# Optimization experiments

Measured on AMD Instinct MI355X. Metric: run time of the kernel, lower is better.

## Reference

```python
"""One layer of a chunk-causal hybrid streaming-encoder trunk (post-norm, DeepNorm scaling).

Inputs:
  x : (BATCH, SEQ, D_MODEL) float32 residual stream (assumed normalised embeddings)
  p : (DEPTH, BATCH, SEQ, 256) float32 per-layer input embeddings
  plus all learned parameters (leading DEPTH axis for per-layer tensors).
Output: (BATCH, SEQ, D_MODEL).

Per layer l:
  h = x @ W_in                              single combined input projection, columns split into
                                            [sgu u | sgu v | hgrn q | hgrn f | hgrn i | hgrn out-gate | merge gate A | merge gate B]
  A: chunked spatial gating unit (gMLP):    u * (W_s v + b) in 128-position blocks, 8 groups, W_s block-lower-triangular on 64-frame chunks
  B: HGRN2 recurrence (8 heads, 128x128 state), chunkwise over 64-frame chunks, lower-bounded forget gate
  merge: m = sig(gA) * (yA @ W_A) + sig(gB) * (yB @ W_B);  x <- LN(alpha x + m @ W_o)
  channel mixer: W_down( gelu(causal_dwconv3(x W_gate)) * (x W_val) )
  per-layer embedding: e = sig(x W_pg) * (p[l] W_pp)
  x <- LN(alpha x + ffn + e)
"""
import jax, jax.numpy as jnp
from jax import lax

D_MODEL = 1024
BATCH = 8
SEQ = 4096
DEPTH = 1

CHUNK = 64
SGU_BLOCK = 128
SGU_WIDTH = 1024
SGU_GROUPS = 8
SGU_GROUP_DIM = SGU_WIDTH // SGU_GROUPS
HGRN_WIDTH = 1024
HGRN_EXPAND = 128
HGRN_HEADS = HGRN_WIDTH // HGRN_EXPAND
N_BRANCH = 2
D_FF = 2816
CONV_WIDTH = 3
PLE_DIM = 256
LN_EPS = 1e-5
RMS_EPS = 1e-6
ALPHA = (2 * DEPTH) ** 0.25
BETA = (8 * DEPTH) ** -0.25
IN_COLS = 2 * SGU_WIDTH + 4 * HGRN_WIDTH + N_BRANCH * D_MODEL


def layer_norm(x, g, b):
    xf = x.astype(jnp.float32)
    mu = jnp.mean(xf, axis=-1, keepdims=True)
    var = jnp.mean(jnp.square(xf - mu), axis=-1, keepdims=True)
    return ((xf - mu) * lax.rsqrt(var + LN_EPS)).astype(x.dtype) * g + b


def sgu_mixer(u, v, w_s, b_s, g_v, b_v):
    """Spatial gating: u * (W_s v + b) inside 128-position blocks.
    u, v: (B, T, SGU_WIDTH); w_s: (G, 128, 128) [t, s]; b_s: (G, 128)."""
    bsz, t_len, _ = u.shape
    n_blk = t_len // SGU_BLOCK
    v = layer_norm(v, g_v, b_v).reshape(bsz, n_blk, SGU_BLOCK, SGU_GROUPS, SGU_GROUP_DIM)
    chunk_id = jnp.arange(SGU_BLOCK) // CHUNK
    mask = chunk_id[:, None] >= chunk_id[None, :]
    w = jnp.where(mask[None], w_s, jnp.zeros((), w_s.dtype))
    mixed = jnp.einsum('gts,bnsgc->bntgc', w, v) + b_s.T[None, None, :, :, None]
    return u * mixed.reshape(bsz, t_len, SGU_WIDTH)


def hgrn2_mixer(q, f_pre, i_in, og, lb, g_norm):
    """HGRN2: S_t = diag(f_t) S_{t-1} + (1 - f_t) i_t^T, o_t = S_t^T q_t, chunkwise.
    q, f_pre, i_in, og: (B, T, HGRN_WIDTH); lb: (HGRN_WIDTH,) lower bound."""
    bsz, t_len, _ = q.shape
    n_chunk = t_len // CHUNK
    f32 = jnp.float32
    qf = jax.nn.silu(q.astype(f32))
    f = lb + (1.0 - lb) * jax.nn.sigmoid(f_pre.astype(f32))
    kf = 1.0 - f
    logf = jnp.log(f)

    def to_chunks(z):
        return z.reshape(bsz, n_chunk, CHUNK, HGRN_HEADS, HGRN_EXPAND).transpose(1, 0, 3, 2, 4)

    qc, kc, ic = to_chunks(qf), to_chunks(kf), to_chunks(i_in.astype(f32))
    cc = jnp.cumsum(to_chunks(logf), axis=3)
    tri = jnp.tril(jnp.ones((CHUNK, CHUNK), dtype=bool))

    def step(state, inp):
        qk, kk, ik, ck = inp
        diff = ck[:, :, :, None, :] - ck[:, :, None, :, :]
        decay = jnp.exp(jnp.where(tri[None, None, :, :, None], diff, -jnp.inf))
        attn = jnp.einsum('bhte,bhse,bhtse->bhts', qk, kk, decay)
        o = (jnp.einsum('bhts,bhsv->bhtv', attn, ik)
             + jnp.einsum('bhte,bhev->bhtv', qk * jnp.exp(ck), state))
        c_last = ck[:, :, -1:, :]
        state = (jnp.exp(c_last[:, :, 0, :])[..., None] * state
                 + jnp.einsum('bhse,bhsv->bhev', kk * jnp.exp(c_last - ck), ik))
        return state, o

    s0 = jnp.zeros((bsz, HGRN_HEADS, HGRN_EXPAND, HGRN_EXPAND), f32)
    _, o = lax.scan(step, s0, (qc, kc, ic, cc))
    o = o.transpose(1, 0, 3, 2, 4).reshape(bsz, t_len, HGRN_HEADS, HGRN_EXPAND)
    o = o * lax.rsqrt(jnp.mean(jnp.square(o), axis=-1, keepdims=True) + RMS_EPS)
    o = o.reshape(bsz, t_len, HGRN_WIDTH).astype(q.dtype) * g_norm
    return o * jax.nn.silu(og)


def causal_dwconv(x, w, b):
    """Depthwise causal conv over positions. x: (B,T,C); w: (CONV_WIDTH, C); b: (C,)."""
    y = lax.conv_general_dilated(
        x, w[:, None, :], window_strides=(1,), padding=[(CONV_WIDTH - 1, 0)],
        dimension_numbers=('NWC', 'WIO', 'NWC'), feature_group_count=x.shape[-1])
    return y + b


def conv_ffn(x, w_up, conv_w, conv_b, w_down):
    h = x @ w_up
    gate, val = h[..., :D_FF], h[..., D_FF:]
    gate = causal_dwconv(gate, conv_w, conv_b)
    return (jax.nn.gelu(gate) * val) @ w_down


def setup_inputs(seed: int = 0) -> dict:
    key = jax.random.key(seed)
    ks = jax.random.split(key, 24)
    n = lambda k, s, sc: jax.random.normal(k, s, jnp.float32) * sc
    L, D = DEPTH, D_MODEL
    return {
        "x": n(ks[0], (BATCH, SEQ, D), 1.0),
        "p": n(ks[1], (L, BATCH, SEQ, PLE_DIM), 1.0),
        "w_in": n(ks[2], (L, D, IN_COLS), D ** -0.5),
        "sgu_w_s": n(ks[3], (L, SGU_GROUPS, SGU_BLOCK, SGU_BLOCK), SGU_BLOCK ** -0.5),
        "sgu_b_s": 1.0 + n(ks[4], (L, SGU_GROUPS, SGU_BLOCK), 0.02),
        "sgu_norm_g": 1.0 + n(ks[5], (L, SGU_WIDTH), 0.02),
        "sgu_norm_b": n(ks[6], (L, SGU_WIDTH), 0.02),
        "hgrn_lb_logits": n(ks[7], (L + 1, HGRN_WIDTH), 0.1),
        "hgrn_norm_g": 1.0 + n(ks[8], (L, HGRN_WIDTH), 0.02),
        "w_branch": n(ks[9], (L, N_BRANCH, SGU_WIDTH, D), SGU_WIDTH ** -0.5),
        "w_out": n(ks[10], (L, D, D), D ** -0.5 * BETA),
        "ln1_g": 1.0 + n(ks[11], (L, D), 0.02),
        "ln1_b": n(ks[12], (L, D), 0.02),
        "ffn_w_up": n(ks[13], (L, D, 2 * D_FF), D ** -0.5),
        "ffn_conv_w": n(ks[14], (L, CONV_WIDTH, D_FF), CONV_WIDTH ** -0.5),
        "ffn_conv_b": n(ks[15], (L, D_FF), 0.02),
        "ffn_w_down": n(ks[16], (L, D_FF, D), D_FF ** -0.5 * BETA),
        "ln2_g": 1.0 + n(ks[17], (L, D), 0.02),
        "ln2_b": n(ks[18], (L, D), 0.02),
        "ple_w_proj": n(ks[19], (L, PLE_DIM, D), PLE_DIM ** -0.5 * BETA),
        "ple_w_gate": n(ks[20], (L, D, D), D ** -0.5),
    }


def reference(x, p, w_in, sgu_w_s, sgu_b_s, sgu_norm_g, sgu_norm_b, hgrn_lb_logits,
              hgrn_norm_g, w_branch, w_out, ln1_g, ln1_b, ffn_w_up, ffn_conv_w,
              ffn_conv_b, ffn_w_down, ln2_g, ln2_b, ple_w_proj, ple_w_gate):
    splits = [SGU_WIDTH, 2 * SGU_WIDTH,
              2 * SGU_WIDTH + HGRN_WIDTH, 2 * SGU_WIDTH + 2 * HGRN_WIDTH,
              2 * SGU_WIDTH + 3 * HGRN_WIDTH, 2 * SGU_WIDTH + 4 * HGRN_WIDTH,
              2 * SGU_WIDTH + 4 * HGRN_WIDTH + D_MODEL]
    lb_all = jnp.cumsum(jax.nn.softmax(hgrn_lb_logits.astype(jnp.float32), axis=0), axis=0)
    for l in range(DEPTH):
        h = x @ w_in[l]
        u, v, q, f_pre, i_in, og, g_a, g_b = jnp.split(h, splits, axis=-1)
        y_a = sgu_mixer(jax.nn.gelu(u), jax.nn.gelu(v), sgu_w_s[l], sgu_b_s[l],
                        sgu_norm_g[l], sgu_norm_b[l])
        y_b = hgrn2_mixer(q, f_pre, i_in, og, lb_all[l], hgrn_norm_g[l])
        merged = (jax.nn.sigmoid(g_a) * (y_a @ w_branch[l, 0])
                  + jax.nn.sigmoid(g_b) * (y_b @ w_branch[l, 1]))
        x = layer_norm(ALPHA * x + merged @ w_out[l], ln1_g[l], ln1_b[l])
        ffn = conv_ffn(x, ffn_w_up[l], ffn_conv_w[l], ffn_conv_b[l], ffn_w_down[l])
        ple = jax.nn.sigmoid(x @ ple_w_gate[l]) * (p[l] @ ple_w_proj[l])
        x = layer_norm(ALPHA * x + ffn + ple, ln2_g[l], ln2_b[l])
    return x
```

## Files before the change

### kernel.hip

```cpp
#include <hip/hip_runtime.h>
#include <hip/hip_cooperative_groups.h>
#include <cstdio>
#include <cstdint>
namespace cg = cooperative_groups;

#define LAS __attribute__((address_space(3)))
typedef unsigned short bf16_t;
typedef short bf16x8 __attribute__((ext_vector_type(8)));
typedef float f32x4 __attribute__((ext_vector_type(4)));
typedef float f32x2 __attribute__((ext_vector_type(2)));
typedef unsigned u32x4 __attribute__((ext_vector_type(4)));
typedef unsigned u32x2 __attribute__((ext_vector_type(2)));

constexpr int M = 32768, D = 1024, SEQ = 4096, DFF = 2816, PLE = 256;
constexpr float LN_EPS = 1e-5f, RMS_EPS = 1e-6f;
constexpr float ALPHA = 1.189207115002721f;
constexpr int LDS_BYTES = 147456;

constexpr size_t MiB = 1u << 20;
constexpr size_t WS_LB = MiB / 2;
constexpr size_t WS_WIN = 1 * MiB, WS_WA = 17 * MiB, WS_WB = 19 * MiB, WS_WOUT = 21 * MiB, WS_WUP = 23 * MiB, WS_WDN = 34 * MiB, WS_WPG = 40 * MiB, WS_WPP = 42 * MiB;
constexpr size_t WS_DTAB = 43 * MiB;
constexpr size_t WS_XBF = 48 * MiB;
constexpr size_t WS_Q = 112 * MiB;
constexpr size_t WS_LOGF = 176 * MiB;
constexpr size_t WS_I = 240 * MiB;
constexpr size_t WS_OG = 304 * MiB;
constexpr size_t WS_U = 368 * MiB;
constexpr size_t WS_HH = 112 * MiB;
constexpr size_t WS_PBF = 496 * MiB;
constexpr size_t WS_NEED = 512 * MiB;

typedef __bf16 bf16x2_t __attribute__((ext_vector_type(2)));
__device__ __forceinline__ unsigned cvt_pk_bf16(float lo, float hi) { const f32x2 v = {lo, hi}; const bf16x2_t b = __builtin_convertvector(v, bf16x2_t); return __builtin_bit_cast(unsigned, b); }
__device__ __forceinline__ float bf_lo(unsigned w) { return __uint_as_float(w << 16); }
__device__ __forceinline__ float bf_hi(unsigned w) { return __uint_as_float(w & 0xffff0000u); }
__device__ __forceinline__ float bf2f(bf16_t h) { return __uint_as_float((unsigned)h << 16); }
__device__ __forceinline__ unsigned pk_f16(float lo, float hi) { const _Float16 a = (_Float16)lo, b = (_Float16)hi; return (unsigned)__builtin_bit_cast(unsigned short, a) | ((unsigned)__builtin_bit_cast(unsigned short, b) << 16); }
__device__ __forceinline__ float h_lo(unsigned w) { return (float)__builtin_bit_cast(_Float16, (unsigned short)(w & 0xffffu)); }
__device__ __forceinline__ float h_hi(unsigned w) { return (float)__builtin_bit_cast(_Float16, (unsigned short)(w >> 16)); }
__device__ __forceinline__ float sigmoidf_(float x) { return __builtin_amdgcn_rcpf(1.0f + __expf(-x)); }
__device__ __forceinline__ float siluf_(float x) { return x * sigmoidf_(x); }
__device__ __forceinline__ float geluf_(float x) { return x * sigmoidf_(1.5957691216057308f * (x + 0.044715f * x * x * x)); }
__device__ __forceinline__ int lane_id() { int l = (int)__builtin_amdgcn_mbcnt_hi(~0u, __builtin_amdgcn_mbcnt_lo(~0u, 0u)); asm volatile("" : "+v"(l)); return l; }
__device__ __forceinline__ float shfl_xor_l(float v, int o, int l) { return __int_as_float(__builtin_amdgcn_ds_bpermute((l ^ o) << 2, __float_as_int(v))); }
__device__ __forceinline__ float wave_sum(float v) {
    const int l = lane_id();
#pragma unroll
    for (int o = 1; o < 64; o <<= 1) v += shfl_xor_l(v, o, l);
    return v;
}

namespace pg8 {
constexpr int BM = 256, BK = 64, HALF = 128, HTB = HALF * BK * 2, STAGE_BYTES = 8 * HTB, NXCD = 8, WGM = 8;
__host__ __device__ __forceinline__ int lds_byte(int r, int c) { const int st = (r >> 4) * 2 + (c >> 5), rr = r & 15, cc = c & 31, ob = rr * 64 + cc * 2; return st * 1024 + (ob ^ (((ob >> 9) & 1) << 5)); }
__host__ __device__ __forceinline__ void stage_rc(int b, int& R, int& C) { const int st = b / 1024, sb = b % 1024, swz = sb ^ (((sb >> 9) & 1) << 5); R = (st >> 1) * 16 + swz / 64; C = (st & 1) * 32 + (swz % 64) / 2; }
__host__ __device__ __forceinline__ int perm32(int rho) { const int n = rho >> 4, i = rho & 15; return 8 * (i >> 2) + 4 * n + (i & 3); }

struct Unit { int pm, pn; };
struct Gemm { const bf16_t* A; const bf16_t* Bt; int M, N, K, lda; };

struct StaticOrder {
    int nM, nN, nwg, G, c;
    __device__ void init(int M_, int N_, int G_, int c_) { nM = M_ / BM; nN = N_ / BM; nwg = nM * nN; G = G_; c = c_; }
    __device__ bool next(int i, Unit& u) const {
        const long L = (long)i * G + c; if (L >= nwg) return false;
        int wgid = (int)L; { const int q = nwg / NXCD, r = nwg % NXCD, xcd = wgid % NXCD, off = wgid / NXCD; wgid = (xcd < r ? xcd * (q + 1) : r * (q + 1) + (xcd - r) * q) + off; }
        const int nig = WGM * nN, gid = wgid / nig, fm = gid * WGM, gsz = (nM - fm) < WGM ? (nM - fm) : WGM;
        u.pm = fm + ((wgid % nig) % gsz); u.pn = (wgid % nig) / gsz; return true;
    }
};

template <class Epi>
__device__ __forceinline__ void gemm_phase(LAS unsigned char* lds, const Gemm g, const StaticOrder& S, const Epi& E, const int wv) {
    int tid_ = wv * 64 + lane_id(); asm volatile("" : "+v"(tid_));
    const int tid = tid_, wid = __builtin_amdgcn_readfirstlane(tid >> 6), lane = tid & 63, wr = wid >> 2, wc = wid & 3, fr = lane & 15, fq = lane >> 4;
    const int K = g.K, nt = K / BK, lda = g.lda;
    unsigned voffA[2], voffB[2];
#pragma unroll
    for (int i = 0; i < 2; ++i) { int R, C; stage_rc(tid * 16 + i * 8192, R, C); const int Rb = Epi::PERM ? ((R & ~31) + perm32(R & 31)) : R;
        voffA[i] = (unsigned)(R * lda + C) * 2u; voffB[i] = (unsigned)(Rb * K + C) * 2u; }
    const size_t kstep = (size_t)(BK * 2);
// ... 98 lines not shown
            for (int bj = 0; bj < 2; ++bj) { f32x4 v0 = acc[ai][bj][m][0], v1 = acc[ai][bj][m][1];
                asm volatile("; act %c2" : "+v"(v0), "+v"(v1) : "i"(ACT));
                float o[8];
#pragma unroll
                for (int j = 0; j < 4; ++j) { o[j] = act_apply<ACT>(v0[j], lbv[bj][j]); o[4 + j] = act_apply<ACT>(v1[j], lbv[bj][4 + j]); }
                u32x4 w;
                if (ACT == ACT_LOGF) { w.x = pk_f16(o[0], o[1]); w.y = pk_f16(o[2], o[3]); w.z = pk_f16(o[4], o[5]); w.w = pk_f16(o[6], o[7]); }
                else { w.x = cvt_pk_bf16(o[0], o[1]); w.y = cvt_pk_bf16(o[2], o[3]); w.z = cvt_pk_bf16(o[4], o[5]); w.w = cvt_pk_bf16(o[6], o[7]); }
                *(u32x4*)(rowp + bj * HALF) = w; } }
}
struct EpiSec {
    static constexpr bool PERM = true;
    bf16_t* d0; size_t sec_stride; int acts; int ldc, sec_cols; const float* lb;
    __device__ __forceinline__ void operator()(const f32x4 (&acc)[2][2][4][2], const Unit& u, int wr, int wc, int fr, int fq) const {
        { int t_ = lane_id(); asm volatile("" : "+v"(t_)); fr = t_ & 15; fq = (t_ >> 4) & 3; }
        const int colt = u.pn * BM, sec = colt / sec_cols, colin = colt - sec * sec_cols;
        bf16_t* base = d0 + (size_t)sec * sec_stride;
        const int a = (acts >> (4 * sec)) & 15;
        const int row0 = u.pm * BM + wr * 64 + fr, col0 = colin + wc * 32 + 8 * fq;
        if (a == ACT_NONE) epi16_store<ACT_NONE>(acc, base, ldc, row0, col0, lb);
        else if (a == ACT_GELU) epi16_store<ACT_GELU>(acc, base, ldc, row0, col0, lb);
        else if (a == ACT_SILU) epi16_store<ACT_SILU>(acc, base, ldc, row0, col0, lb);
        else if (a == ACT_SIGM) epi16_store<ACT_SIGM>(acc, base, ldc, row0, col0, lb);
        else epi16_store<ACT_LOGF>(acc, base, ldc, row0, col0, lb);
    }
};
enum { MODE_T = 0, MODE_M = 1, MODE_Z = 2, MODE_E = 3, MODE_PLE = 4, MODE_FIN = 5 };
__device__ __forceinline__ f32x4 ld_bf4(const bf16_t* p) { const u32x2 w = *(const u32x2*)p; return (f32x4){bf_lo(w.x), bf_hi(w.x), bf_lo(w.y), bf_hi(w.y)}; }
__device__ __forceinline__ void st_bf4(bf16_t* p, const f32x4 o) { u32x2 w; w.x = cvt_pk_bf16(o[0], o[1]); w.y = cvt_pk_bf16(o[2], o[3]); *(u32x2*)p = w; }
template <int MODE> struct EpiF32 {
    static constexpr bool PERM = false;
    float* out; const float* in; const bf16_t* g; const bf16_t* ib; int ldib; bf16_t* ob; int ldob;
    __device__ __forceinline__ void operator()(const f32x4 (&acc)[2][2][4][2], const Unit& u, int wr, int wc, int fr, int fq) const {
        { int t_ = lane_id(); asm volatile("" : "+v"(t_)); fr = t_ & 15; fq = (t_ >> 4) & 3; }
        const int row0 = u.pm * BM + wr * 64 + fr, col0 = u.pn * BM + wc * 32 + 4 * fq;
#pragma unroll
        for (int ai = 0; ai < 2; ++ai)
#pragma unroll
            for (int m = 0; m < 4; ++m) { const size_t r = (size_t)(row0 + ai * HALF + m * 16);
#pragma unroll
                for (int bj = 0; bj < 2; ++bj)
#pragma unroll
                    for (int n = 0; n < 2; ++n) { const int c = col0 + bj * HALF + n * 16; const f32x4 v = acc[ai][bj][m][n];
                        if (MODE == MODE_T) { st_bf4(ob + r * ldob + c, v * ld_bf4(g + r * 1024 + c)); }
                        else if (MODE == MODE_M) { st_bf4(ob + r * ldob + c, ld_bf4(ib + r * ldib + c) + v * ld_bf4(g + r * 1024 + c)); }
                        else if (MODE == MODE_Z) { const f32x4 xx = *(const f32x4*)(in + r * 1024 + c); st_bf4(ob + r * ldob + c, xx * ALPHA + v); }
                        else if (MODE == MODE_E) { st_bf4(ob + r * ldob + c, v); }
                        else if (MODE == MODE_PLE) { const f32x4 e = ld_bf4(ib + r * ldib + c); st_bf4(ob + r * ldob + c, (f32x4){sigmoidf_(v[0]) * e[0], sigmoidf_(v[1]) * e[1], sigmoidf_(v[2]) * e[2], sigmoidf_(v[3]) * e[3]}); }
                        else { const f32x4 x1 = ld_bf4(g + r * 1024 + c), pl = ld_bf4(ib + r * ldib + c); *(f32x4*)(out + r * 1024 + c) = x1 * ALPHA + pl + v; }
                    }
                asm volatile("" ::: "memory"); }
    }
};
}

__device__ __forceinline__ void p0_transpose_item(const float* W, int K, int N, bf16_t* WT, int row_off, LAS float* scr, int item, int lane) {
    const int nblk = N / 32, kb = item / nblk, nb = item % nblk, k0 = 64 * kb, n0 = 32 * nb;
#pragma unroll 8
    for (int i = 0; i < 32; ++i) { const int kk = 2 * i + (lane >> 5); scr[kk * 33 + (lane & 31)] = W[(size_t)(k0 + kk) * N + n0 + (lane & 31)]; }
    asm volatile("s_waitcnt lgkmcnt(0)" ::: "memory");
    const int c = lane & 7;
#pragma unroll
    for (int j = 0; j < 4; ++j) { const int n = (lane >> 3) + 8 * j; const LAS float* s = scr + (8 * c) * 33 + n;
        u32x4 o; o.x = cvt_pk_bf16(s[0 * 33], s[1 * 33]); o.y = cvt_pk_bf16(s[2 * 33], s[3 * 33]); o.z = cvt_pk_bf16(s[4 * 33], s[5 * 33]); o.w = cvt_pk_bf16(s[6 * 33], s[7 * 33]);
        *(u32x4*)(WT + (size_t)(row_off + n0 + n) * K + k0 + 8 * c) = o; }
    asm volatile("s_waitcnt lgkmcnt(0)" ::: "memory");
}
__device__ __forceinline__ void cvt_f32_bf16(const float* src, bf16_t* dst, size_t nvec, size_t gt, size_t nthreads) {
    size_t i = gt;
    for (; i + 3 * nthreads < nvec; i += 4 * nthreads) { f32x4 a[4], b[4];
#pragma unroll
        for (int u = 0; u < 4; ++u) { a[u] = *(const f32x4*)(src + (i + u * nthreads) * 8); b[u] = *(const f32x4*)(src + (i + u * nthreads) * 8 + 4); }
#pragma unroll
        for (int u = 0; u < 4; ++u) { u32x4 o; o.x = cvt_pk_bf16(a[u][0], a[u][1]); o.y = cvt_pk_bf16(a[u][2], a[u][3]); o.z = cvt_pk_bf16(b[u][0], b[u][1]); o.w = cvt_pk_bf16(b[u][2], b[u][3]); *(u32x4*)(dst + (i + u * nthreads) * 8) = o; } }
    for (; i < nvec; i += nthreads) { const f32x4 a = *(const f32x4*)(src + i * 8), b = *(const f32x4*)(src + i * 8 + 4);
        u32x4 o; o.x = cvt_pk_bf16(a[0], a[1]); o.y = cvt_pk_bf16(a[2], a[3]); o.z = cvt_pk_bf16(b[0], b[1]); o.w = cvt_pk_bf16(b[2], b[3]); *(u32x4*)(dst + i * 8) = o; }
}

__device__ __forceinline__ bf16x8 ldfrag(const LAS bf16_t* base, int row, int ld, int k) { return *(const LAS bf16x8*)(base + row * ld + k); }

__device__ __forceinline__ void hgrn_pass_b2(LAS unsigned char* lds, const _Float16* LOGF, const bf16_t* I, bf16_t* U, float* Dtab, int itemA, int itemB, const int wv) {
    int tid_ = wv * 64 + lane_id(); asm volatile("" : "+v"(tid_)); const int tid = tid_, lane = tid & 63, w = tid >> 6;
    const int e = tid & 127, part = tid >> 7;
    float lf[2][16], cum[2][16]; unsigned short iv[2][16]; float sum[2];
#pragma unroll
    for (int u = 0; u < 2; ++u) { const int item = u ? itemB : itemA; const int c = item & 63, bh = item >> 6, h = bh & 7, b = bh >> 3; const size_t r0 = (size_t)b * SEQ + (size_t)c * 64;
#pragma unroll
        for (int j = 0; j < 16; ++j) { const size_t off = (r0 + 16 * part + j) * 1024 + h * 128 + e; lf[u][j] = (float)LOGF[off]; iv[u][j] = I[off]; } }
#pragma unroll
    for (int u = 0; u < 2; ++u) { LAS bf16_t* kT = (LAS bf16_t*)(lds + u * 38912); LAS bf16_t* iT = kT + 128 * 72; LAS float* tot = (LAS float*)(iT + 128 * 72);
        float s = 0.f;
#pragma unroll
        for (int j = 0; j < 16; ++j) { s += lf[u][j]; cum[u][j] = s; }
        sum[u] = s; tot[part * 128 + e] = s;
        u32x4 w0, w1;
        w0.x = iv[u][0] | ((unsigned)iv[u][1] << 16); w0.y = iv[u][2] | ((unsigned)iv[u][3] << 16); w0.z = iv[u][4] | ((unsigned)iv[u][5] << 16); w0.w = iv[u][6] | ((unsigned)iv[u][7] << 16);
        w1.x = iv[u][8] | ((unsigned)iv[u][9] << 16); w1.y = iv[u][10] | ((unsigned)iv[u][11] << 16); w1.z = iv[u][12] | ((unsigned)iv[u][13] << 16); w1.w = iv[u][14] | ((unsigned)iv[u][15] << 16);
        *(LAS u32x4*)(iT + e * 72 + 16 * part) = w0; *(LAS u32x4*)(iT + e * 72 + 16 * part + 8) = w1; }
    __syncthreads();
#pragma unroll
    for (int u = 0; u < 2; ++u) { const int item = u ? itemB : itemA; LAS bf16_t* kT = (LAS bf16_t*)(lds + u * 38912); LAS bf16_t* iT = kT + 128 * 72; LAS float* tot = (LAS float*)(iT + 128 * 72);
        float off = 0.f, total = 0.f;
#pragma unroll
        for (int p = 0; p < 4; ++p) { const float t = tot[p * 128 + e]; if (p < part) off += t; total += t; }
        float kp[16];
#pragma unroll
// ... 170 lines not shown
            bf16_t* up = UU + (r0 + t) * 1024 + g * 128 + 16 * w + (lane >> 4) * 4;
            const u32x2 uu = *(const u32x2*)up;
            u32x2 o; o.x = cvt_pk_bf16(bf_lo(uu.x) * (acc[0] + bsv), bf_hi(uu.x) * (acc[1] + bsv)); o.y = cvt_pk_bf16(bf_lo(uu.y) * (acc[2] + bsv), bf_hi(uu.y) * (acc[3] + bsv));
            *(u32x2*)up = o; }
        __syncthreads();
    }
}

template <int MODE> __device__ __forceinline__ void ln_row2(float* row0, float* row1, bf16_t* xb0, bf16_t* xb1, const float* g, const float* b, int lane) {
    f32x4* xr0 = (f32x4*)row0 + lane; f32x4* xr1 = (f32x4*)row1 + lane; f32x4 v0[4], v1[4]; float s0 = 0.f, s1 = 0.f;
#pragma unroll
    for (int j = 0; j < 4; ++j) { v0[j] = xr0[64 * j]; v1[j] = xr1[64 * j]; }
#pragma unroll
    for (int j = 0; j < 4; ++j) { s0 += (v0[j][0] + v0[j][1]) + (v0[j][2] + v0[j][3]); s1 += (v1[j][0] + v1[j][1]) + (v1[j][2] + v1[j][3]); }
    const float m0 = wave_sum(s0) * (1.f / 1024.f), m1 = wave_sum(s1) * (1.f / 1024.f); float q0 = 0.f, q1 = 0.f;
#pragma unroll
    for (int j = 0; j < 4; ++j) { v0[j] = v0[j] - m0; v1[j] = v1[j] - m1; q0 += (v0[j][0] * v0[j][0] + v0[j][1] * v0[j][1]) + (v0[j][2] * v0[j][2] + v0[j][3] * v0[j][3]); q1 += (v1[j][0] * v1[j][0] + v1[j][1] * v1[j][1]) + (v1[j][2] * v1[j][2] + v1[j][3] * v1[j][3]); }
    const float r0 = rsqrtf(wave_sum(q0) * (1.f / 1024.f) + LN_EPS), r1 = rsqrtf(wave_sum(q1) * (1.f / 1024.f) + LN_EPS);
#pragma unroll
    for (int j = 0; j < 4; ++j) { const f32x4 gg = *((const f32x4*)g + lane + 64 * j), bb = *((const f32x4*)b + lane + 64 * j); const f32x4 y0 = v0[j] * r0 * gg + bb, y1 = v1[j] * r1 * gg + bb;
        if (MODE == 0) { u32x2 o; o.x = cvt_pk_bf16(y0[0], y0[1]); o.y = cvt_pk_bf16(y0[2], y0[3]); *((u32x2*)xb0 + lane + 64 * j) = o; xr0[64 * j] = y0 * ALPHA;
                         u32x2 p; p.x = cvt_pk_bf16(y1[0], y1[1]); p.y = cvt_pk_bf16(y1[2], y1[3]); *((u32x2*)xb1 + lane + 64 * j) = p; xr1[64 * j] = y1 * ALPHA; }
        else { xr0[64 * j] = y0; xr1[64 * j] = y1; } }
}

__device__ __forceinline__ void ln1_rows_bf16(const bf16_t* z0, const bf16_t* z1, bf16_t* x0, bf16_t* x1, const float* g, const float* b, int lane) {
    float v[2][16];
#pragma unroll
    for (int u = 0; u < 2; ++u) { const bf16_t* zp = (u ? z1 : z0) + lane * 16; const u32x4 a = *(const u32x4*)zp, c = *(const u32x4*)(zp + 8);
        v[u][0] = bf_lo(a.x); v[u][1] = bf_hi(a.x); v[u][2] = bf_lo(a.y); v[u][3] = bf_hi(a.y); v[u][4] = bf_lo(a.z); v[u][5] = bf_hi(a.z); v[u][6] = bf_lo(a.w); v[u][7] = bf_hi(a.w);
        v[u][8] = bf_lo(c.x); v[u][9] = bf_hi(c.x); v[u][10] = bf_lo(c.y); v[u][11] = bf_hi(c.y); v[u][12] = bf_lo(c.z); v[u][13] = bf_hi(c.z); v[u][14] = bf_lo(c.w); v[u][15] = bf_hi(c.w); }
    float gg[16], bb[16];
#pragma unroll
    for (int k = 0; k < 4; ++k) { const f32x4 g4 = *(const f32x4*)(g + lane * 16 + 4 * k), b4 = *(const f32x4*)(b + lane * 16 + 4 * k);
#pragma unroll
        for (int j = 0; j < 4; ++j) { gg[4 * k + j] = g4[j]; bb[4 * k + j] = b4[j]; } }
#pragma unroll
    for (int u = 0; u < 2; ++u) { float s = 0.f;
#pragma unroll
        for (int j = 0; j < 16; ++j) s += v[u][j];
        const float mean = wave_sum(s) * (1.f / 1024.f); float q = 0.f;
#pragma unroll
        for (int j = 0; j < 16; ++j) { v[u][j] -= mean; q += v[u][j] * v[u][j]; }
        const float rstd = rsqrtf(wave_sum(q) * (1.f / 1024.f) + LN_EPS);
        float y[16];
#pragma unroll
        for (int j = 0; j < 16; ++j) y[j] = v[u][j] * rstd * gg[j] + bb[j];
        u32x4 o0, o1;
        o0.x = cvt_pk_bf16(y[0], y[1]); o0.y = cvt_pk_bf16(y[2], y[3]); o0.z = cvt_pk_bf16(y[4], y[5]); o0.w = cvt_pk_bf16(y[6], y[7]);
        o1.x = cvt_pk_bf16(y[8], y[9]); o1.y = cvt_pk_bf16(y[10], y[11]); o1.z = cvt_pk_bf16(y[12], y[13]); o1.w = cvt_pk_bf16(y[14], y[15]);
        bf16_t* xp = (u ? x1 : x0) + lane * 16; *(u32x4*)xp = o0; *(u32x4*)(xp + 8) = o1; }
}

__device__ __forceinline__ void conv_pass(bf16_t* HH, const float* cw, const float* cb, int gt, int nthreads) {
    for (int task = gt; task < 352 * 1024; task += nthreads) {
        const int strip = task % 352, rb = task / 352, c0 = strip * 8; const size_t r0 = (size_t)rb * 32; const int t0 = (int)(r0 & (SEQ - 1));
        float w0[8], w1[8], w2[8], bb[8], gm2[8], gm1[8];
#pragma unroll
        for (int j = 0; j < 8; ++j) { w0[j] = cw[c0 + j]; w1[j] = cw[DFF + c0 + j]; w2[j] = cw[2 * DFF + c0 + j]; bb[j] = cb[c0 + j]; gm2[j] = 0.f; gm1[j] = 0.f; }
        if (t0 != 0) { const u32x4 a = *(const u32x4*)(HH + (r0 - 2) * 5632 + c0), b = *(const u32x4*)(HH + (r0 - 1) * 5632 + c0);
            gm2[0] = bf_lo(a.x); gm2[1] = bf_hi(a.x); gm2[2] = bf_lo(a.y); gm2[3] = bf_hi(a.y); gm2[4] = bf_lo(a.z); gm2[5] = bf_hi(a.z); gm2[6] = bf_lo(a.w); gm2[7] = bf_hi(a.w);
            gm1[0] = bf_lo(b.x); gm1[1] = bf_hi(b.x); gm1[2] = bf_lo(b.y); gm1[3] = bf_hi(b.y); gm1[4] = bf_lo(b.z); gm1[5] = bf_hi(b.z); gm1[6] = bf_lo(b.w); gm1[7] = bf_hi(b.w); }
#pragma unroll 8
        for (int rr = 0; rr < 32; ++rr) { bf16_t* rp = HH + (r0 + rr) * 5632 + c0;
            const u32x4 a = *(const u32x4*)rp, vv = *(const u32x4*)(rp + DFF);
            const float gc[8] = {bf_lo(a.x), bf_hi(a.x), bf_lo(a.y), bf_hi(a.y), bf_lo(a.z), bf_hi(a.z), bf_lo(a.w), bf_hi(a.w)};
            const float vl[8] = {bf_lo(vv.x), bf_hi(vv.x), bf_lo(vv.y), bf_hi(vv.y), bf_lo(vv.z), bf_hi(vv.z), bf_lo(vv.w), bf_hi(vv.w)};
            float o[8];
#pragma unroll
            for (int j = 0; j < 8; ++j) { const float y = w0[j] * gm2[j] + w1[j] * gm1[j] + w2[j] * gc[j] + bb[j]; o[j] = geluf_(y) * vl[j]; gm2[j] = gm1[j]; gm1[j] = gc[j]; }
            u32x4 ow; ow.x = cvt_pk_bf16(o[0], o[1]); ow.y = cvt_pk_bf16(o[2], o[3]); ow.z = cvt_pk_bf16(o[4], o[5]); ow.w = cvt_pk_bf16(o[6], o[7]);
            *(u32x4*)(rp + DFF) = ow; }
    }
}

struct Args { const float* in[21]; float* out; unsigned char* ws; };

typedef const Args __attribute__((address_space(4))) * ArgsP;
__device__ __forceinline__ ArgsP get_args() { ArgsP p = (ArgsP)__builtin_amdgcn_kernarg_segment_ptr(); asm volatile("" : "+s"(p)); return p; }
#define WSP(T, off) ((T*)(ap->ws + (off)))

#define XB_TMO      128
#define XB_XCNT(j)  (256  + 64 * (j))
#define XB_XSUB(j)  (1280 + 64 * (j))
#define XB_XGEN(j)  (2304 + 64 * (j))
#define XB_TOP      3328
#define XB_TOPGEN   3392
#define XCD_BAR_WORDS 3456
#define XB_SPIN_CAP (1u << 22)
__device__ __forceinline__ unsigned xb_ld(unsigned* p)              { return __hip_atomic_load(p, __ATOMIC_RELAXED, __HIP_MEMORY_SCOPE_AGENT); }
__device__ __forceinline__ unsigned xb_add(unsigned* p, unsigned v) { return __hip_atomic_fetch_add(p, v, __ATOMIC_RELAXED, __HIP_MEMORY_SCOPE_AGENT); }
__device__ __forceinline__ unsigned xb_xcc_id() { return (unsigned)__builtin_amdgcn_s_getreg((3 << 11) | 20) & 0xFu; }
#define XB_SPIN(cond, bar) do { unsigned _sp = 0; while (cond) { __builtin_amdgcn_s_sleep(1); \
    if ((++_sp & 255u) == 0u) { if (xb_ld(&(bar)[XB_TMO])) break; if (_sp > XB_SPIN_CAP) { atomicAdd(&(bar)[XB_TMO], 1u); break; } } } } while (0)
struct XcdBarrier { unsigned* bar; unsigned x; volatile LAS unsigned* st; };
__device__ __forceinline__ XcdBarrier xcd_barrier_post(unsigned* bar, volatile LAS unsigned* st) {
    XcdBarrier b; b.bar = bar; b.x = xb_xcc_id(); b.st = st;
    if (threadIdx.x == 0) (void)xb_add(&bar[XB_XCNT(b.x)], 1u);
    return b;
}
__device__ __forceinline__ void xcd_barrier_complete(unsigned* bar, unsigned x, unsigned& nloc, unsigned& nx) {
    const unsigned Gn = gridDim.x * gridDim.y * gridDim.z;
    unsigned sum, cnt, mine, sp = 0u;
    for (;;) {
        sum = 0u; cnt = 0u; mine = 0u;
#pragma unroll
        for (unsigned j = 0; j < 16; ++j) { const unsigned c = xb_ld(&bar[XB_XCNT(j)]); sum += c; cnt += (c > 0u) ? 1u : 0u; mine = (j == x) ? c : mine; }
        if (sum == Gn) break;
        __builtin_amdgcn_s_sleep(1);
        if ((++sp & 255u) == 0u) { if (xb_ld(&bar[XB_TMO])) break; if (sp > XB_SPIN_CAP) { atomicAdd(&bar[XB_TMO], 1u); break; } }
    }
    nloc = mine > 0u ? mine : 1u; nx = cnt > 0u ? cnt : 1u;
}
__device__ __forceinline__ void xcd_barrier(const XcdBarrier& b, const bool leader) {
    asm volatile("s_waitcnt vmcnt(0)" ::: "memory");
    __syncthreads();
    if (leader) {
        unsigned* bar = b.bar;
        __builtin_amdgcn_s_waitcnt(0);
        unsigned nloc = b.st[0], nx = b.st[1];
        if (nloc == 0u) { xcd_barrier_complete(bar, b.x, nloc, nx); b.st[0] = nloc; b.st[1] = nx; }
        const unsigned old = xb_add(&bar[XB_XSUB(b.x)], 1u);
        const unsigned gen = old / nloc;
        if (old + 1u == (gen + 1u) * nloc) {
            __builtin_amdgcn_fence(__ATOMIC_RELEASE, "agent");
            asm volatile("s_waitcnt vmcnt(0)" ::: "memory");
            const unsigned og = xb_add(&bar[XB_TOP], 1u);
            const unsigned tg = og / nx;
            if (og + 1u == (tg + 1u) * nx) xb_add(&bar[XB_TOPGEN], 1u);
            else XB_SPIN(xb_ld(&bar[XB_TOPGEN]) == tg, bar);
            __builtin_amdgcn_fence(__ATOMIC_ACQUIRE, "agent");
            xb_add(&bar[XB_XGEN(b.x)], 1u);
            asm volatile("s_waitcnt vmcnt(0)" ::: "memory");
        } else {
            XB_SPIN(xb_ld(&bar[XB_XGEN(b.x)]) == gen, bar);
            __builtin_amdgcn_fence(__ATOMIC_ACQUIRE, "agent");
            asm volatile("s_waitcnt vmcnt(0)" ::: "memory");
        }
    }
    __syncthreads();
}
#define SYNC() do { XcdBarrier xb_; xb_.bar = (unsigned*)get_args()->ws; xb_.x = xb_xcc_id(); xb_.st = (volatile LAS unsigned*)(lds + LDS_BYTES - 16); xcd_barrier(xb_, wv == 0 && lane_id() == 0); } while (0)
__global__ void __launch_bounds__(512, 2) fwd_kernel(Args a_unused) {
    extern __shared__ __attribute__((aligned(16))) unsigned char lds_raw[];
    LAS unsigned char* lds = (LAS unsigned char*)lds_raw;
    if (gridDim.x == 0x7fffffffu) cg::this_grid().sync();
    if (threadIdx.x < 4) ((volatile LAS unsigned*)(lds + LDS_BYTES - 16))[threadIdx.x] = 0u;
    __syncthreads();
    (void)xcd_barrier_post((unsigned*)get_args()->ws, (volatile LAS unsigned*)(lds + LDS_BYTES - 16));
    const int wv = __builtin_amdgcn_readfirstlane((int)threadIdx.x >> 6);
#define lane (lane_id())
#define gt ((int)(blockIdx.x * 512 + wv * 64 + lane_id()))
#define wave (wv)
#define G ((int)gridDim.x)
#define bx ((int)blockIdx.x)
#define nthreads (G * 512)
#define gw (bx * 8 + wave)
#define NGW (G * 8)

    {
        ArgsP ap = get_args();
        const float* w_in = ap->in[2]; const float* w_branch = ap->in[9]; const float* w_out = ap->in[10]; const float* w_up = ap->in[13]; const float* w_down = ap->in[16]; const float* w_pp = ap->in[19]; const float* w_pg = ap->in[20];
        LAS float* scr = (LAS float*)(lds + wave * 16384);
        constexpr int I_IN = 16 * 256, I_SQ = 16 * 32, I_UP = 16 * 176, I_DN = 44 * 32, I_PP = 4 * 32;
        constexpr int NITEMS = I_IN + 4 * I_SQ + I_UP + I_DN + I_PP;
        for (int it = gw; it < NITEMS; it += NGW) {
            int r = it;
            if (r < I_IN) { const int nb = r % 256, sec = nb >> 5;
                const int nsec = sec == 0 ? 4 : sec == 1 ? 5 : sec == 2 ? 0 : sec == 3 ? 1 : sec == 4 ? 2 : sec == 5 ? 3 : sec;
                p0_transpose_item(w_in, 1024, 8192, WSP(bf16_t, WS_WIN), (nsec - sec) * 1024, scr, r, lane); continue; } r -= I_IN;
            if (r < I_SQ) { p0_transpose_item(w_branch, 1024, 1024, WSP(bf16_t, WS_WA), 0, scr, r, lane); continue; } r -= I_SQ;
            if (r < I_SQ) { p0_transpose_item(w_branch + 1024 * 1024, 1024, 1024, WSP(bf16_t, WS_WB), 0, scr, r, lane); continue; } r -= I_SQ;
            if (r < I_SQ) { p0_transpose_item(w_out, 1024, 1024, WSP(bf16_t, WS_WOUT), 0, scr, r, lane); continue; } r -= I_SQ;
            if (r < I_SQ) { p0_transpose_item(w_pg, 1024, 1024, WSP(bf16_t, WS_WPG), 0, scr, r, lane); continue; } r -= I_SQ;
            if (r < I_UP) { p0_transpose_item(w_up, 1024, 5632, WSP(bf16_t, WS_WUP), 0, scr, r, lane); continue; } r -= I_UP;
            if (r < I_DN) { p0_transpose_item(w_down, 2816, 1024, WSP(bf16_t, WS_WDN), 0, scr, r, lane); continue; } r -= I_DN;
            p0_transpose_item(w_pp, 256, 1024, WSP(bf16_t, WS_WPP), 0, scr, r, lane);
        }
        cvt_f32_bf16(ap->in[0], WSP(bf16_t, WS_XBF), (size_t)M * D / 8, (size_t)gt, (size_t)nthreads);
        cvt_f32_bf16(ap->in[1], WSP(bf16_t, WS_PBF), (size_t)M * PLE / 8, (size_t)gt, (size_t)nthreads);
        if (gt < 1024) { const float* lbl = ap->in[7]; WSP(float, WS_LB)[gt] = sigmoidf_(lbl[gt] - lbl[1024 + gt]); }
    }
    SYNC();

    {
        ArgsP ap = get_args();
        pg8::Gemm g{WSP(bf16_t, WS_XBF), WSP(bf16_t, WS_WIN), M, 4096, 1024, 1024}; pg8::StaticOrder S; S.init(M, 4096, G, bx);
        pg8::EpiSec E{WSP(bf16_t, WS_Q), (size_t)32 * MiB, pg8::ACT_SILU | (pg8::ACT_LOGF << 4) | (pg8::ACT_NONE << 8) | (pg8::ACT_SILU << 12), 1024, 1024, WSP(float, WS_LB)};
        pg8::gemm_phase<pg8::EpiSec>(lds, g, S, E, wv);
    }
    SYNC();

    { ArgsP ap = get_args();
      for (int item = bx; item < 4096; item += 2 * G) { const int itemB = item + G < 4096 ? item + G : item;
        hgrn_pass_b2(lds, WSP(_Float16, WS_LOGF), WSP(bf16_t, WS_I), WSP(bf16_t, WS_U), WSP(float, WS_DTAB), item, itemB, wv); } }
    SYNC();
    { ArgsP ap = get_args(); hgrn_scan(WSP(bf16_t, WS_U), WSP(float, WS_DTAB), gt, nthreads); }
    SYNC();
    { ArgsP ap = get_args();
      for (int item = bx; item < 4096; item += G) hgrn_pass_ad(lds, WSP(bf16_t, WS_Q), WSP(_Float16, WS_LOGF), WSP(bf16_t, WS_I), WSP(bf16_t, WS_OG), WSP(bf16_t, WS_U), ap->in[8], item, wv); }
    SYNC();

    {
        ArgsP ap = get_args();
        pg8::Gemm g{WSP(bf16_t, WS_XBF), WSP(bf16_t, WS_WIN + 8 * MiB), M, 4096, 1024, 1024}; pg8::StaticOrder S; S.init(M, 4096, G, bx);
        pg8::EpiSec E{WSP(bf16_t, WS_LOGF), (size_t)32 * MiB, pg8::ACT_GELU | (pg8::ACT_GELU << 4) | (pg8::ACT_SIGM << 8) | (pg8::ACT_SIGM << 12), 1024, 1024, WSP(float, WS_LB)};
        pg8::gemm_phase<pg8::EpiSec>(lds, g, S, E, wv);
    }
    SYNC();

    { ArgsP ap = get_args();
      for (int nb = bx; nb < 256; nb += G) sgu_item(lds, WSP(bf16_t, WS_LOGF), WSP(bf16_t, WS_I), ap->in[3], ap->in[4], ap->in[5], ap->in[6], nb, wv); }
    SYNC();

    {
        ArgsP ap = get_args();
        pg8::StaticOrder S; S.init(M, 1024, G, bx);
        bf16_t* Tb = (bf16_t*)ap->out;
        { pg8::Gemm g{WSP(bf16_t, WS_LOGF), WSP(bf16_t, WS_WA), M, 1024, 1024, 1024}; pg8::EpiF32<pg8::MODE_T> E{nullptr, nullptr, WSP(bf16_t, WS_OG), nullptr, 0, Tb, 1024}; pg8::gemm_phase<pg8::EpiF32<pg8::MODE_T>>(lds, g, S, E, wv); }
        { pg8::Gemm g{WSP(bf16_t, WS_Q), WSP(bf16_t, WS_WB), M, 1024, 1024, 1024}; pg8::EpiF32<pg8::MODE_M> E{nullptr, nullptr, WSP(bf16_t, WS_U), Tb, 1024, WSP(bf16_t, WS_XBF), 1024}; pg8::gemm_phase<pg8::EpiF32<pg8::MODE_M>>(lds, g, S, E, wv); }
    }
    SYNC();

    {
        ArgsP ap = get_args();
        pg8::StaticOrder S; S.init(M, 1024, G, bx);
        pg8::Gemm g{WSP(bf16_t, WS_XBF), WSP(bf16_t, WS_WOUT), M, 1024, 1024, 1024}; pg8::EpiF32<pg8::MODE_Z> E{nullptr, ap->in[0], nullptr, nullptr, 0, (bf16_t*)ap->out, 1024}; pg8::gemm_phase<pg8::EpiF32<pg8::MODE_Z>>(lds, g, S, E, wv);
    }
    SYNC();

    { ArgsP ap = get_args(); const bf16_t* Zb = (const bf16_t*)ap->out; bf16_t* X1 = WSP(bf16_t, WS_XBF); const float* g1 = ap->in[11]; const float* b1 = ap->in[12];
      for (int m = 2 * gw; m < M; m += 2 * NGW) ln1_rows_bf16(Zb + (size_t)m * 1024, Zb + (size_t)(m + 1) * 1024, X1 + (size_t)m * 1024, X1 + (size_t)(m + 1) * 1024, g1, b1, lane); }
    SYNC();

    {
        ArgsP ap = get_args();
        pg8::Gemm g{WSP(bf16_t, WS_XBF), WSP(bf16_t, WS_WUP), M, 5632, 1024, 1024}; pg8::StaticOrder S; S.init(M, 5632, G, bx);
        pg8::EpiSec E{WSP(bf16_t, WS_HH), 0, 0, 5632, 8192, WSP(float, WS_LB)};
        pg8::gemm_phase<pg8::EpiSec>(lds, g, S, E, wv);
    }
    SYNC();

    { ArgsP ap = get_args(); conv_pass(WSP(bf16_t, WS_HH), ap->in[14], ap->in[15], gt, nthreads); }
    SYNC();

    {
        ArgsP ap = get_args();
        pg8::StaticOrder S; S.init(M, 1024, G, bx);
        bf16_t* E1 = WSP(bf16_t, WS_HH);
        { pg8::Gemm g{WSP(bf16_t, WS_PBF), WSP(bf16_t, WS_WPP), M, 1024, 256, 256}; pg8::EpiF32<pg8::MODE_E> E{nullptr, nullptr, nullptr, nullptr, 0, E1, 5632}; pg8::gemm_phase<pg8::EpiF32<pg8::MODE_E>>(lds, g, S, E, wv); }
        { pg8::Gemm g{WSP(bf16_t, WS_XBF), WSP(bf16_t, WS_WPG), M, 1024, 1024, 1024}; pg8::EpiF32<pg8::MODE_PLE> E{nullptr, nullptr, nullptr, E1, 5632, E1, 5632}; pg8::gemm_phase<pg8::EpiF32<pg8::MODE_PLE>>(lds, g, S, E, wv); }
        { pg8::Gemm g{WSP(bf16_t, WS_HH) + DFF, WSP(bf16_t, WS_WDN), M, 1024, 2816, 5632}; pg8::EpiF32<pg8::MODE_FIN> E{ap->out, nullptr, WSP(bf16_t, WS_XBF), E1, 5632, nullptr, 0}; pg8::gemm_phase<pg8::EpiF32<pg8::MODE_FIN>>(lds, g, S, E, wv); }
    }
    SYNC();

    { ArgsP ap = get_args(); float* OUT = ap->out; const float* g2 = ap->in[17]; const float* b2 = ap->in[18];
      for (int m = 2 * gw; m < M; m += 2 * NGW) ln_row2<1>(OUT + (size_t)m * 1024, OUT + (size_t)(m + 1) * 1024, nullptr, nullptr, g2, b2, lane); }
}
#undef wave
#undef G
#undef bx
#undef nthreads
#undef gw
#undef NGW
#undef lane
#undef gt
extern "C" void kernel_launch(void* const* d_in, const int* in_sizes, int n_in, void* d_out, int out_size, void* d_ws, size_t ws_size, hipStream_t stream) {
    static int grid = 0;
    if (grid == 0) {
        if (n_in != 21 || out_size != M * D || ws_size < WS_NEED) { fprintf(stderr, "kernel_launch: unexpected shapes (n_in %d out %d ws %zu)\n", n_in, out_size, ws_size); grid = -1; return; }
        int dev = 0, cus = 0, per_cu = 0;
        hipGetDevice(&dev);
        hipDeviceGetAttribute(&cus, hipDeviceAttributeMultiprocessorCount, dev);
        hipFuncSetAttribute((const void*)fwd_kernel, hipFuncAttributeMaxDynamicSharedMemorySize, LDS_BYTES);
        hipOccupancyMaxActiveBlocksPerMultiprocessor(&per_cu, (const void*)fwd_kernel, 512, LDS_BYTES);
        if (per_cu < 1) per_cu = 1;
        grid = cus * per_cu;
        (void)hipGetLastError();
    }
    if (grid < 0) return;
    if (hipMemsetAsync(d_ws, 0, 16384, stream) != hipSuccess) { fprintf(stderr, "memset failed\n"); return; }
    Args a{};
    for (int i = 0; i < 21; ++i) a.in[i] = (const float*)d_in[i];
    a.out = (float*)d_out; a.ws = (unsigned char*)d_ws;
    void* args[] = {&a};
    hipError_t e = hipLaunchCooperativeKernel((const void*)fwd_kernel, dim3(grid), dim3(512), args, LDS_BYTES, stream);
    if (e != hipSuccess) fprintf(stderr, "cooperative launch failed: %s (grid %d)\n", hipGetErrorString(e), grid);
}
```

Measured before the change: 2.043 ms.

## Fuse causal depthwise conv and gating into the up-projection GEMM epilogue

Up-projection weight columns are interleaved so each 256-column tile holds matching gate and value channels. The epilogue then computes the 3-tap causal conv, GELU and value product in registers using DPP lane shifts and LDS, and writes a compact 2816-wide activation. This removes the separate conv pass that re-read and rewrote the 5632-wide bf16 buffer. Conv taps that cross tile row boundaries are saved to fp32 side buffers and fixed up in the next phase, and the PLE GEMMs move into that phase with their own buffer. The price is a more complex epilogue with an extra barrier and a boundary fix-up pass.

```diff
diff --git a/kernel.hip b/kernel.hip
--- a/kernel.hip
+++ b/kernel.hip
@@ -27,7 +27,9 @@
 constexpr size_t WS_I = 240 * MiB;
 constexpr size_t WS_OG = 304 * MiB;
 constexpr size_t WS_U = 368 * MiB;
-constexpr size_t WS_HH = 112 * MiB;
+constexpr size_t WS_ACT = 112 * MiB;
+constexpr size_t WS_E1 = 288 * MiB;
+constexpr size_t WS_GL = 464 * MiB, WS_GF = 468 * MiB, WS_VF = 472 * MiB;
 constexpr size_t WS_PBF = 496 * MiB;
 constexpr size_t WS_NEED = 512 * MiB;
 
@@ -232,6 +234,59 @@
                 asm volatile("" ::: "memory"); }
     }
 };
+__device__ __forceinline__ float dpp_f(float old, float src, const int ctrl) {
+    return ctrl == 0x111 ? __int_as_float(__builtin_amdgcn_update_dpp(__float_as_int(old), __float_as_int(src), 0x111, 0xf, 0xf, false))
+         : ctrl == 0x112 ? __int_as_float(__builtin_amdgcn_update_dpp(__float_as_int(old), __float_as_int(src), 0x112, 0xf, 0xf, false))
+         : ctrl == 0x121 ? __int_as_float(__builtin_amdgcn_update_dpp(__float_as_int(old), __float_as_int(src), 0x121, 0xf, 0xf, false))
+         :                 __int_as_float(__builtin_amdgcn_update_dpp(__float_as_int(old), __float_as_int(src), 0x122, 0xf, 0xf, false));
+}
+struct EpiConv {
+    static constexpr bool PERM = true;
+    bf16_t* act; const float* cw; const float* cb; float* GL; float* GF; float* VF; LAS float* X;
+    __device__ __forceinline__ void operator()(const f32x4 (&acc)[2][2][4][2], const Unit& u, int wr, int wc, int fr, int fq) const {
+        { const int t_ = lane_id(); fr = t_ & 15; fq = (t_ >> 4) & 3; }
+        const int chl = wc * 32 + 8 * fq, ch0 = u.pn * 128 + chl;
+        if (fr >= 14) {
+#pragma unroll
+            for (int ai = 0; ai < 2; ++ai) { LAS float* xp = X + ((ai * 2 + wr) * 2 + (fr - 14)) * 128 + chl; *(LAS f32x4*)xp = acc[ai][0][3][0]; *(LAS f32x4*)(xp + 4) = acc[ai][0][3][1]; }
+            if (wr == 1) { float* gp = GL + ((size_t)u.pm * 2 + (fr - 14)) * 2816 + ch0; *(f32x4*)gp = acc[1][0][3][0]; *(f32x4*)(gp + 4) = acc[1][0][3][1]; }
+        }
+        if (wr == 0 && fr < 2) { float* gp = GF + ((size_t)u.pm * 2 + fr) * 2816 + ch0; *(f32x4*)gp = acc[0][0][0][0]; *(f32x4*)(gp + 4) = acc[0][0][0][1];
+                                 float* vp = VF + ((size_t)u.pm * 2 + fr) * 2816 + ch0; *(f32x4*)vp = acc[0][1][0][0]; *(f32x4*)(vp + 4) = acc[0][1][0][1]; }
+        asm volatile("s_waitcnt lgkmcnt(0)" ::: "memory"); __builtin_amdgcn_s_barrier(); asm volatile("" ::: "memory");
+        float w0[8], w1[8], w2[8], bb[8];
+#pragma unroll
+        for (int h = 0; h < 2; ++h) { const f32x4 a = *(const f32x4*)(cw + ch0 + 4 * h), b = *(const f32x4*)(cw + 2816 + ch0 + 4 * h), c = *(const f32x4*)(cw + 2 * 2816 + ch0 + 4 * h), d = *(const f32x4*)(cb + ch0 + 4 * h);
+#pragma unroll
+            for (int j = 0; j < 4; ++j) { w0[4 * h + j] = a[j]; w1[4 * h + j] = b[j]; w2[4 * h + j] = c[j]; bb[4 * h + j] = d[j]; } }
+#pragma unroll
+        for (int ai = 0; ai < 2; ++ai) {
+            float t1[8], t2[8];
+            const int src = wr == 1 ? ai * 2 : (ai == 1 ? 1 : -1);
+            if (src >= 0) { const LAS float* xa = X + (src * 2 + 1) * 128 + chl; const LAS float* xb = X + (src * 2 + 0) * 128 + chl;
+                const f32x4 a0 = *(const LAS f32x4*)xa, a1 = *(const LAS f32x4*)(xa + 4), b0 = *(const LAS f32x4*)xb, b1 = *(const LAS f32x4*)(xb + 4);
+#pragma unroll
+                for (int j = 0; j < 4; ++j) { t1[j] = a0[j]; t1[4 + j] = a1[j]; t2[j] = fr == 0 ? b0[j] : a0[j]; t2[4 + j] = fr == 0 ? b1[j] : a1[j]; } }
+            else {
+#pragma unroll
+                for (int k = 0; k < 8; ++k) { t1[k] = 0.f; t2[k] = 0.f; } }
+#pragma unroll
+            for (int m = 0; m < 4; ++m) {
+                float o[8];
+#pragma unroll
+                for (int n = 0; n < 2; ++n)
+#pragma unroll
+                    for (int j = 0; j < 4; ++j) { const int k = 4 * n + j; const float g = acc[ai][0][m][n][j];
+                        if (m > 0) { const float gp = acc[ai][0][m - 1][n][j]; t1[k] = dpp_f(0.f, gp, 0x121); t2[k] = dpp_f(0.f, gp, 0x122); }
+                        const float p1 = dpp_f(t1[k], g, 0x111), p2 = dpp_f(t2[k], g, 0x112);
+                        const float y = w0[k] * p2 + w1[k] * p1 + w2[k] * g + bb[k];
+                        o[k] = geluf_(y) * acc[ai][1][m][n][j]; }
+                u32x4 w; w.x = cvt_pk_bf16(o[0], o[1]); w.y = cvt_pk_bf16(o[2], o[3]); w.z = cvt_pk_bf16(o[4], o[5]); w.w = cvt_pk_bf16(o[6], o[7]);
+                *(u32x4*)(act + (size_t)(u.pm * BM + ai * HALF + wr * 64 + m * 16 + fr) * 2816 + ch0) = w;
+            }
+        }
+    }
+};
 }
 
 __device__ __forceinline__ void p0_transpose_item(const float* W, int K, int N, bf16_t* WT, int row_off, LAS float* scr, int item, int lane) {
@@ -508,26 +563,15 @@
         bf16_t* xp = (u ? x1 : x0) + lane * 16; *(u32x4*)xp = o0; *(u32x4*)(xp + 8) = o1; }
 }
 
-__device__ __forceinline__ void conv_pass(bf16_t* HH, const float* cw, const float* cb, int gt, int nthreads) {
-    for (int task = gt; task < 352 * 1024; task += nthreads) {
-        const int strip = task % 352, rb = task / 352, c0 = strip * 8; const size_t r0 = (size_t)rb * 32; const int t0 = (int)(r0 & (SEQ - 1));
-        float w0[8], w1[8], w2[8], bb[8], gm2[8], gm1[8];
-#pragma unroll
-        for (int j = 0; j < 8; ++j) { w0[j] = cw[c0 + j]; w1[j] = cw[DFF + c0 + j]; w2[j] = cw[2 * DFF + c0 + j]; bb[j] = cb[c0 + j]; gm2[j] = 0.f; gm1[j] = 0.f; }
-        if (t0 != 0) { const u32x4 a = *(const u32x4*)(HH + (r0 - 2) * 5632 + c0), b = *(const u32x4*)(HH + (r0 - 1) * 5632 + c0);
-            gm2[0] = bf_lo(a.x); gm2[1] = bf_hi(a.x); gm2[2] = bf_lo(a.y); gm2[3] = bf_hi(a.y); gm2[4] = bf_lo(a.z); gm2[5] = bf_hi(a.z); gm2[6] = bf_lo(a.w); gm2[7] = bf_hi(a.w);
-            gm1[0] = bf_lo(b.x); gm1[1] = bf_hi(b.x); gm1[2] = bf_lo(b.y); gm1[3] = bf_hi(b.y); gm1[4] = bf_lo(b.z); gm1[5] = bf_hi(b.z); gm1[6] = bf_lo(b.w); gm1[7] = bf_hi(b.w); }
-#pragma unroll 8
-        for (int rr = 0; rr < 32; ++rr) { bf16_t* rp = HH + (r0 + rr) * 5632 + c0;
-            const u32x4 a = *(const u32x4*)rp, vv = *(const u32x4*)(rp + DFF);
-            const float gc[8] = {bf_lo(a.x), bf_hi(a.x), bf_lo(a.y), bf_hi(a.y), bf_lo(a.z), bf_hi(a.z), bf_lo(a.w), bf_hi(a.w)};
-            const float vl[8] = {bf_lo(vv.x), bf_hi(vv.x), bf_lo(vv.y), bf_hi(vv.y), bf_lo(vv.z), bf_hi(vv.z), bf_lo(vv.w), bf_hi(vv.w)};
-            float o[8];
-#pragma unroll
-            for (int j = 0; j < 8; ++j) { const float y = w0[j] * gm2[j] + w1[j] * gm1[j] + w2[j] * gc[j] + bb[j]; o[j] = geluf_(y) * vl[j]; gm2[j] = gm1[j]; gm1[j] = gc[j]; }
-            u32x4 ow; ow.x = cvt_pk_bf16(o[0], o[1]); ow.y = cvt_pk_bf16(o[2], o[3]); ow.z = cvt_pk_bf16(o[4], o[5]); ow.w = cvt_pk_bf16(o[6], o[7]);
-            *(u32x4*)(rp + DFF) = ow; }
-    }
+__device__ __forceinline__ void conv_fixup(bf16_t* ACT, const float* GL, const float* GF, const float* VF, const float* cw, const float* cb, int g_t, int nth) {
+    for (int task = g_t; task < 128 * 2 * 704; task += nth) { const int ch = (task % 704) * 4, rr = (task / 704) & 1, pm = task / 1408;
+        if ((pm & 15) == 0) continue;
+        const float* gl = GL + (size_t)(pm - 1) * 2 * 2816 + ch; const float* gf = GF + (size_t)pm * 2 * 2816 + ch;
+        const f32x4 a = rr == 0 ? *(const f32x4*)gl : *(const f32x4*)(gl + 2816), b = rr == 0 ? *(const f32x4*)(gl + 2816) : *(const f32x4*)gf, c = rr == 0 ? *(const f32x4*)gf : *(const f32x4*)(gf + 2816);
+        const f32x4 v = *(const f32x4*)(VF + ((size_t)pm * 2 + rr) * 2816 + ch);
+        const f32x4 w0 = *(const f32x4*)(cw + ch), w1 = *(const f32x4*)(cw + 2816 + ch), w2 = *(const f32x4*)(cw + 2 * 2816 + ch), bb = *(const f32x4*)(cb + ch);
+        const f32x4 y = w0 * a + w1 * b + w2 * c + bb;
+        pg8::st_bf4(ACT + (size_t)(pm * 256 + rr) * 2816 + ch, (f32x4){geluf_(y[0]) * v[0], geluf_(y[1]) * v[1], geluf_(y[2]) * v[2], geluf_(y[3]) * v[3]}); }
 }
 
 struct Args { const float* in[21]; float* out; unsigned char* ws; };
@@ -629,7 +673,8 @@
             if (r < I_SQ) { p0_transpose_item(w_branch + 1024 * 1024, 1024, 1024, WSP(bf16_t, WS_WB), 0, scr, r, lane); continue; } r -= I_SQ;
             if (r < I_SQ) { p0_transpose_item(w_out, 1024, 1024, WSP(bf16_t, WS_WOUT), 0, scr, r, lane); continue; } r -= I_SQ;
             if (r < I_SQ) { p0_transpose_item(w_pg, 1024, 1024, WSP(bf16_t, WS_WPG), 0, scr, r, lane); continue; } r -= I_SQ;
-            if (r < I_UP) { p0_transpose_item(w_up, 1024, 5632, WSP(bf16_t, WS_WUP), 0, scr, r, lane); continue; } r -= I_UP;
+            if (r < I_UP) { const int n0 = 32 * (r % 176), isv = n0 >= 2816 ? 1 : 0, c0 = n0 - isv * 2816;
+                p0_transpose_item(w_up, 1024, 5632, WSP(bf16_t, WS_WUP), (c0 >> 7) * 256 + isv * 128 + (c0 & 127) - n0, scr, r, lane); continue; } r -= I_UP;
             if (r < I_DN) { p0_transpose_item(w_down, 2816, 1024, WSP(bf16_t, WS_WDN), 0, scr, r, lane); continue; } r -= I_DN;
             p0_transpose_item(w_pp, 256, 1024, WSP(bf16_t, WS_WPP), 0, scr, r, lane);
         }
@@ -692,21 +737,25 @@
     {
         ArgsP ap = get_args();
         pg8::Gemm g{WSP(bf16_t, WS_XBF), WSP(bf16_t, WS_WUP), M, 5632, 1024, 1024}; pg8::StaticOrder S; S.init(M, 5632, G, bx);
-        pg8::EpiSec E{WSP(bf16_t, WS_HH), 0, 0, 5632, 8192, WSP(float, WS_LB)};
-        pg8::gemm_phase<pg8::EpiSec>(lds, g, S, E, wv);
-    }
-    SYNC();
-
-    { ArgsP ap = get_args(); conv_pass(WSP(bf16_t, WS_HH), ap->in[14], ap->in[15], gt, nthreads); }
+        pg8::EpiConv E{WSP(bf16_t, WS_ACT), ap->in[14], ap->in[15], WSP(float, WS_GL), WSP(float, WS_GF), WSP(float, WS_VF), (LAS float*)(lds + 131072)};
+        pg8::gemm_phase<pg8::EpiConv>(lds, g, S, E, wv);
+    }
+    SYNC();
+
+    {
+        ArgsP ap = get_args();
+        conv_fixup(WSP(bf16_t, WS_ACT), WSP(float, WS_GL), WSP(float, WS_GF), WSP(float, WS_VF), ap->in[14], ap->in[15], gt, nthreads);
+        pg8::StaticOrder S; S.init(M, 1024, G, bx);
+        bf16_t* E1 = WSP(bf16_t, WS_E1);
+        { pg8::Gemm g{WSP(bf16_t, WS_PBF), WSP(bf16_t, WS_WPP), M, 1024, 256, 256}; pg8::EpiF32<pg8::MODE_E> E{nullptr, nullptr, nullptr, nullptr, 0, E1, 1024}; pg8::gemm_phase<pg8::EpiF32<pg8::MODE_E>>(lds, g, S, E, wv); }
+        { pg8::Gemm g{WSP(bf16_t, WS_XBF), WSP(bf16_t, WS_WPG), M, 1024, 1024, 1024}; pg8::EpiF32<pg8::MODE_PLE> E{nullptr, nullptr, nullptr, E1, 1024, E1, 1024}; pg8::gemm_phase<pg8::EpiF32<pg8::MODE_PLE>>(lds, g, S, E, wv); }
+    }
     SYNC();
 
     {
         ArgsP ap = get_args();
         pg8::StaticOrder S; S.init(M, 1024, G, bx);
-        bf16_t* E1 = WSP(bf16_t, WS_HH);
-        { pg8::Gemm g{WSP(bf16_t, WS_PBF), WSP(bf16_t, WS_WPP), M, 1024, 256, 256}; pg8::EpiF32<pg8::MODE_E> E{nullptr, nullptr, nullptr, nullptr, 0, E1, 5632}; pg8::gemm_phase<pg8::EpiF32<pg8::MODE_E>>(lds, g, S, E, wv); }
-        { pg8::Gemm g{WSP(bf16_t, WS_XBF), WSP(bf16_t, WS_WPG), M, 1024, 1024, 1024}; pg8::EpiF32<pg8::MODE_PLE> E{nullptr, nullptr, nullptr, E1, 5632, E1, 5632}; pg8::gemm_phase<pg8::EpiF32<pg8::MODE_PLE>>(lds, g, S, E, wv); }
-        { pg8::Gemm g{WSP(bf16_t, WS_HH) + DFF, WSP(bf16_t, WS_WDN), M, 1024, 2816, 5632}; pg8::EpiF32<pg8::MODE_FIN> E{ap->out, nullptr, WSP(bf16_t, WS_XBF), E1, 5632, nullptr, 0}; pg8::gemm_phase<pg8::EpiF32<pg8::MODE_FIN>>(lds, g, S, E, wv); }
+        pg8::Gemm g{WSP(bf16_t, WS_ACT), WSP(bf16_t, WS_WDN), M, 1024, 2816, 2816}; pg8::EpiF32<pg8::MODE_FIN> E{ap->out, nullptr, WSP(bf16_t, WS_XBF), WSP(bf16_t, WS_E1), 1024, nullptr, 0}; pg8::gemm_phase<pg8::EpiF32<pg8::MODE_FIN>>(lds, g, S, E, wv);
     }
     SYNC();
 
```

After: 1.903 ms. 1.07x faster.
